# Kernel optimization log

Measured on AMD Instinct MI355X. Metric: run time of the kernel, lower is better.

The kernel has to match this reference:

```python
import functools
import jax
import jax.numpy as jnp
from jax import lax

D_MODEL = 2048
BATCH = 2
SEQ = 4096
DEPTH = 2
DEC_BATCH = 8
DEC_SEQ = 4
PAST_LEN = 16384
PAGE_SIZE = 128

N_BRANCH = 4
BRANCH_W = D_MODEL // 4
A_W = BRANCH_W
A_GROUPS = 4
A_GW = A_W // A_GROUPS
CHUNK = 128
B_HEADS = 4
B_HD = BRANCH_W // B_HEADS
Q_BLOCK = 128
B_BIAS_INIT = -6.0
C_W = BRANCH_W
C_HD = 64
C_HEADS = C_W // C_HD
C_RW = 64
C_RA = 64
C_RG = 128
C_SHIFT = 3 * C_W + C_RW + C_RA + C_RG
D_W = BRANCH_W
CONV_K = 31
FFN_HIDDEN = -(-8 * D_MODEL // (3 * 256)) * 256

IN_SPLITS = [2 * A_W, 2 * A_W + 3 * BRANCH_W, 2 * A_W + 3 * BRANCH_W + C_SHIFT, 2 * A_W + 3 * BRANCH_W + C_SHIFT + 2 * D_W]
IN_W = 2 * A_W + 3 * BRANCH_W + C_SHIFT + 2 * D_W + N_BRANCH * D_MODEL
C_SPLITS = [C_W, 2 * C_W, 3 * C_W, 3 * C_W + C_RW, 3 * C_W + C_RW + C_RA]
RMS_EPS = 1e-6
LN_EPS = 1e-5
GN_EPS = 64e-5
F32 = jnp.float32


def rmsnorm(x, g):
    xf = x.astype(F32)
    y = xf * lax.rsqrt(jnp.mean(xf * xf, axis=-1, keepdims=True) + RMS_EPS)
    return (y * g.astype(F32)).astype(x.dtype)


def layernorm(x, g, b):
    xf = x.astype(F32)
    xc = xf - jnp.mean(xf, axis=-1, keepdims=True)
    var = jnp.mean(xc * xc, axis=-1, keepdims=True)
    return (xc * lax.rsqrt(var + LN_EPS) * g.astype(F32) + b.astype(F32)).astype(x.dtype)


def gmlp_branch(p_a, ln_g, ln_b, ws, bs, w_o):
    bsz, L, _ = p_a.shape
    z = jax.nn.gelu(p_a)
    u, v = jnp.split(z, 2, axis=-1)
    v = layernorm(v, ln_g, ln_b)
    c = min(L, CHUNK)
    causal = jnp.tril(jnp.ones((c, c), dtype=bool))
    w = jnp.where(causal, ws[:, :c, :c], jnp.zeros((), ws.dtype)).astype(v.dtype)
    vb = v.reshape(bsz, L // c, c, A_GROUPS, A_GW)
    s = jnp.einsum('gts,bnsgc->bntgc', w, vb) + bs[:, :c].T.astype(v.dtype)[None, None, :, :, None]
    y = (u * s.reshape(bsz, L, A_W)) @ w_o
    return y, v


def sb_attend(q, k, v, bias, q_pos, k_pos):
    z = jnp.einsum('bqhd,bkhd->bhqk', q, k).astype(F32) * (B_HD ** -0.5) + bias.astype(F32)[None, :, None, None]
    vis = k_pos[None, :] < q_pos[:, None]
    log_1m = jnp.where(vis, jax.nn.log_sigmoid(-z), 0.0)
    between = lax.cumsum(log_1m, axis=3, reverse=True) - log_1m
    att = jnp.where(vis, jnp.exp(jax.nn.log_sigmoid(z) + between), 0.0)
    return jnp.einsum('bhqk,bkhd->bqhd', att.astype(v.dtype), v)


def sb_prompt(q, k, v, bias):
    bsz, L, H, Dh = q.shape
    nb = L // Q_BLOCK
    qb = jnp.moveaxis(q.reshape(bsz, nb, Q_BLOCK, H, Dh), 1, 0)
    k_pos = jnp.arange(L)

    def one_block(args):
        q_blk, i = args
        return sb_attend(q_blk, k, v, bias, i * Q_BLOCK + jnp.arange(Q_BLOCK), k_pos)

    o = lax.map(one_block, (qb, jnp.arange(nb)))
    return jnp.moveaxis(o, 0, 1).reshape(bsz, L, H, Dh)


def sb_sample(q, k, v, bias, k_past=None, v_past=None):
    P = k_past.shape[1]
    L = q.shape[1]
    k_all = jnp.concatenate([k_past.astype(k.dtype), k], axis=1)
    v_all = jnp.concatenate([v_past.astype(v.dtype), v], axis=1)
    return sb_attend(q, k_all, v_all, bias, P + jnp.arange(L), jnp.arange(P + L))


def wkv_scan(s0, r, w, k, v, kk, a):
    seq = tuple(jnp.moveaxis(t, 1, 0) for t in (r, w, k, v, kk, a))

    def step(s, inp):
        r_t, w_t, k_t, v_t, kk_t, a_t = inp
        s_kk = jnp.einsum('bhvk,bhk->bhv', s, kk_t)
        s = s * w_t[:, :, None, :] - s_kk[..., None] * (kk_t * a_t)[:, :, None, :] + v_t[..., None] * k_t[:, :, None, :]
        return s, jnp.einsum('bhvk,bhk->bhv', s, r_t)

    s, o = lax.scan(step, s0.astype(F32), seq)
    return s, jnp.moveaxis(o, 0, 1)


def rwkv_branch(p_c, shift0, wkv0, mu, w0, w_up, a0, a_up, g_up, k_k, k_a, r_k, gn_g, gn_b, w_o):
    bsz, L, _ = p_c.shape
    pc = p_c.astype(F32)
    prev = jnp.concatenate([shift0.astype(F32)[:, None], pc[:, :-1]], axis=1)
    xs = pc + (prev - pc) * mu.astype(F32)
    r, k, v, xw, xa, xg = jnp.split(xs, C_SPLITS, axis=-1)
    w_log = -jax.nn.softplus(-(w0 + jnp.tanh(xw) @ w_up)) - 0.5
    decay = jnp.exp(-jnp.exp(w_log))
    a = jax.nn.sigmoid(a0 + xa @ a_up)
    g = jax.nn.sigmoid(xg) @ g_up
    hs = (bsz, L, C_HEADS, C_HD)
    kk = (k * k_k).reshape(hs)
    kk = kk * lax.rsqrt(jnp.maximum(jnp.sum(kk * kk, axis=-1, keepdims=True), 1e-24))
    k = k * (1.0 + (a - 1.0) * k_a)
    r, k, v, decay, a = (t.reshape(hs) for t in (r, k, v, decay, a))
    s, o = wkv_scan(wkv0, r, decay, k, v, kk, a)
    oc = o - jnp.mean(o, axis=-1, keepdims=True)
    o = oc * lax.rsqrt(jnp.mean(oc * oc, axis=-1, keepdims=True) + GN_EPS)
    o = o.reshape(bsz, L, C_W) * gn_g + gn_b
    o = o + (jnp.sum(r * k * r_k, axis=-1, keepdims=True) * v).reshape(bsz, L, C_W)
    y = (o * g) @ w_o
    return y.astype(p_c.dtype), s.astype(wkv0.dtype), p_c[:, -1]


def conv_branch(p_d, conv0, conv_w, conv_b, ln_g, ln_b, w_o):
    val, gate = jnp.split(p_d, 2, axis=-1)
    z = val * jax.nn.sigmoid(gate)
    zc = jnp.concatenate([conv0.astype(z.dtype), z], axis=1)
    y = lax.conv_general_dilated(zc, conv_w[:, None, :].astype(z.dtype), window_strides=(1,), padding='VALID',
                                 dimension_numbers=('NWC', 'WIO', 'NWC'), feature_group_count=D_W)
    y = jax.nn.silu(layernorm(y + conv_b.astype(z.dtype), ln_g, ln_b))
    return y @ w_o, zc[:, -(CONV_K - 1):]


def trunk_layer(x, lp, attend, shift0, wkv0, conv0):
    bsz, L, _ = x.shape
    h = rmsnorm(x, lp['norm_mix'])
    p = h @ lp['w_in']
    p_a, p_b, p_c, p_d, p_g = jnp.split(p, IN_SPLITS, axis=-1)
    y_a, v_a = gmlp_branch(p_a, lp['a_ln_g'], lp['a_ln_b'], lp['a_ws'], lp['a_bs'], lp['a_out'])
    q, k, v = jnp.split(p_b, 3, axis=-1)
    hs = (bsz, L, B_HEADS, B_HD)
    q = rmsnorm(q.reshape(hs), lp['b_qn'])
    k = rmsnorm(k.reshape(hs), lp['b_kn'])
    v = v.reshape(hs)
    y_b = attend(q, k, v, lp['b_bias']).reshape(bsz, L, BRANCH_W) @ lp['b_out']
    y_c, wkv1, shift1 = rwkv_branch(p_c, shift0, wkv0, lp['c_mu'], lp['c_w0'], lp['c_w_up'], lp['c_a0'], lp['c_a_up'],
                                    lp['c_g_up'], lp['c_k_k'], lp['c_k_a'], lp['c_r_k'], lp['c_gn_g'], lp['c_gn_b'], lp['c_out'])
    y_d, conv1 = conv_branch(p_d, conv0, lp['d_conv_w'], lp['d_conv_b'], lp['d_ln_g'], lp['d_ln_b'], lp['d_out'])
    gates = jax.nn.sigmoid(p_g.astype(F32)).reshape(bsz, L, N_BRANCH, D_MODEL)
    branches = jnp.stack([y_a, y_b, y_c, y_d], axis=2).astype(F32)
    merged = jnp.sum(gates * branches, axis=2).astype(x.dtype)
    x = x + merged @ lp['w_mix_out']
    h2 = rmsnorm(x, lp['norm_ffn'])
    x = x + (jax.nn.silu(h2 @ lp['f_gate']) * (h2 @ lp['f_up'])) @ lp['f_down']
    return x, k, v, wkv1, shift1, conv1, v_a


def setup_inputs(seed: int = 0) -> dict:
    key = jax.random.key(seed)
    ks = iter(jax.random.split(key, 48))
    nrm = lambda shape, scale: jax.random.normal(next(ks), shape, F32) * scale
    gain = lambda shape: 1.0 + 0.02 * jax.random.normal(next(ks), shape, F32)
    n_pages = PAST_LEN // PAGE_SIZE
    n_used = DEC_BATCH * n_pages
    n_phys = n_used + n_used // 4
    page_table = jax.random.permutation(next(ks), n_phys)[:n_used].reshape(DEC_BATCH, n_pages).astype(jnp.int32)
    return {
        'x_prompt': nrm((BATCH, SEQ, D_MODEL), 1.0),
        'x_sample': nrm((DEC_BATCH, DEC_SEQ, D_MODEL), 1.0),
        'cache_k': nrm((DEPTH, n_phys, PAGE_SIZE, B_HEADS, B_HD), 1.0),
        'cache_v': nrm((DEPTH, n_phys, PAGE_SIZE, B_HEADS, B_HD), 1.0),
        'page_table': page_table,
        'state_wkv': nrm((DEPTH, DEC_BATCH, C_HEADS, C_HD, C_HD), 0.3),
        'state_shift': nrm((DEPTH, DEC_BATCH, C_SHIFT), 1.0),
        'state_conv': nrm((DEPTH, DEC_BATCH, CONV_K - 1, D_W), 0.5),
        'norm_mix': gain((DEPTH, D_MODEL)),
        'w_in': nrm((DEPTH, D_MODEL, IN_W), D_MODEL ** -0.5),
        'a_ln_g': gain((DEPTH, A_W)),
        'a_ln_b': nrm((DEPTH, A_W), 0.02),
        'a_ws': nrm((DEPTH, A_GROUPS, CHUNK, CHUNK), CHUNK ** -0.5),
        'a_bs': 1.0 + nrm((DEPTH, A_GROUPS, CHUNK), 0.1),
        'a_out': nrm((DEPTH, A_W, D_MODEL), A_W ** -0.5),
        'b_qn': gain((DEPTH, B_HD)),
        'b_kn': gain((DEPTH, B_HD)),
        'b_bias': B_BIAS_INIT + nrm((DEPTH, B_HEADS), 0.1),
        'b_out': nrm((DEPTH, BRANCH_W, D_MODEL), BRANCH_W ** -0.5),
        'c_mu': jax.random.uniform(next(ks), (DEPTH, C_SHIFT), F32),
        'c_w0': nrm((DEPTH, C_W), 0.5),
        'c_w_up': nrm((DEPTH, C_RW, C_W), 0.5 * C_RW ** -0.5),
        'c_a0': nrm((DEPTH, C_W), 0.5),
        'c_a_up': nrm((DEPTH, C_RA, C_W), 0.5 * C_RA ** -0.5),
        'c_g_up': nrm((DEPTH, C_RG, C_W), C_RG ** -0.5),
        'c_k_k': 0.85 + nrm((DEPTH, C_W), 0.05),
        'c_k_a': 1.0 + nrm((DEPTH, C_W), 0.05),
        'c_r_k': nrm((DEPTH, C_HEADS, C_HD), 0.1),
        'c_gn_g': gain((DEPTH, C_W)),
        'c_gn_b': nrm((DEPTH, C_W), 0.02),
        'c_out': nrm((DEPTH, C_W, D_MODEL), C_W ** -0.5),
        'd_conv_w': nrm((DEPTH, CONV_K, D_W), CONV_K ** -0.5),
        'd_conv_b': nrm((DEPTH, D_W), 0.02),
        'd_ln_g': gain((DEPTH, D_W)),
        'd_ln_b': nrm((DEPTH, D_W), 0.02),
        'd_out': nrm((DEPTH, D_W, D_MODEL), D_W ** -0.5),
        'w_mix_out': nrm((DEPTH, D_MODEL, D_MODEL), D_MODEL ** -0.5),
        'norm_ffn': gain((DEPTH, D_MODEL)),
        'f_gate': nrm((DEPTH, D_MODEL, FFN_HIDDEN), D_MODEL ** -0.5),
        'f_up': nrm((DEPTH, D_MODEL, FFN_HIDDEN), D_MODEL ** -0.5),
        'f_down': nrm((DEPTH, FFN_HIDDEN, D_MODEL), FFN_HIDDEN ** -0.5),
    }


def reference(x_prompt, x_sample, cache_k, cache_v, page_table, state_wkv, state_shift, state_conv,
              norm_mix, w_in, a_ln_g, a_ln_b, a_ws, a_bs, a_out, b_qn, b_kn, b_bias, b_out,
              c_mu, c_w0, c_w_up, c_a0, c_a_up, c_g_up, c_k_k, c_k_a, c_r_k, c_gn_g, c_gn_b, c_out,
# ... rest of the reference not shown
```

## Files before the change

### kernel.hip

```cpp
#include <hip/hip_runtime.h>
#include <cstdio>
#include <cstdint>

#define LAS __attribute__((address_space(3)))
typedef unsigned short bf16;
typedef short bf16x8 __attribute__((ext_vector_type(8)));
typedef float f32x4 __attribute__((ext_vector_type(4)));
typedef float f32x16 __attribute__((ext_vector_type(16)));
typedef float f32x2 __attribute__((ext_vector_type(2)));
typedef unsigned u32x4 __attribute__((ext_vector_type(4)));
typedef unsigned u32x2 __attribute__((ext_vector_type(2)));
typedef const __attribute__((address_space(4))) float cfloat;

constexpr int D = 2048, SEQ = 4096, NL = 2, NSB = 8, NST = 4, NPAGES = 128, NPHYS = 1280;
constexpr int BW = 512, FF = 5632, INW = 13568, NPRE = 5376, NGATE = 8192, CSHIFT = 1792;
constexpr int MP = 8192, MS = 32, MR = 8224, MPAD = 8448;
constexpr int PA0 = 0, PB0 = 1024, PC0 = 2560, PD0 = 4352;
constexpr float LOG2E = 1.4426950408889634f;

constexpr size_t O_Y = 0, O_KP = 16842752, O_VP = 25231360, O_KS = 33619968, O_VS = 33652736, O_WP = 33685504, O_WS = 33816576,
                 O_SHP = 34340864, O_SHS = 34348032, O_CP = 34376704, O_CS = 34438144, O_GV = 34683904, O_END = 34716672;

constexpr size_t al(size_t x) { return (x + 1048575) & ~(size_t)1048575; }
constexpr size_t WS_CTL = 0, CTL_BYTES = 1048576;
// ... 225 lines not shown
                for (int m = 0; m < 4; ++m) { bf16_t* rowp = G + (size_t)(row0 + ai * HALF + m * 16) * NGATE + col0;
                    const float sc = scv[ai][m];
#pragma unroll
                    for (int bj = 0; bj < 2; ++bj) { const f32x4 v0 = acc[ai][bj][m][0] * sc, v1 = acc[ai][bj][m][1] * sc;
                        u32x4 w; w.x = cvt_pk_bf16(sigmoidf_(v0[0]), sigmoidf_(v0[1])); w.y = cvt_pk_bf16(sigmoidf_(v0[2]), sigmoidf_(v0[3]));
                        w.z = cvt_pk_bf16(sigmoidf_(v1[0]), sigmoidf_(v1[1])); w.w = cvt_pk_bf16(sigmoidf_(v1[2]), sigmoidf_(v1[3]));
                        *(u32x4*)(rowp + bj * HALF) = w; } }
        }
    }
};
__device__ __forceinline__ f32x4 bf4lo(u32x4 g) { return (f32x4){__builtin_bit_cast(float, g.x << 16), __builtin_bit_cast(float, g.x & 0xffff0000u), __builtin_bit_cast(float, g.y << 16), __builtin_bit_cast(float, g.y & 0xffff0000u)}; }
__device__ __forceinline__ f32x4 bf4hi(u32x4 g) { return (f32x4){__builtin_bit_cast(float, g.z << 16), __builtin_bit_cast(float, g.z & 0xffff0000u), __builtin_bit_cast(float, g.w << 16), __builtin_bit_cast(float, g.w & 0xffff0000u)}; }
struct EpiMerge {
    const bf16_t* G; bf16_t* MB;
    __device__ __forceinline__ void operator()(const f32x4 (&acc)[2][1][4][2], f32x4 (&mr)[2][4][2], const Unit& u, int wr, int wc, int fr, int fq) const {
        const int row0 = u.pm * BM + wr * 64 + fr, col0 = u.pn * HALF + wc * 32 + 8 * fq;
        u32x4 gv[2][4];
#pragma unroll
        for (int ai = 0; ai < 2; ++ai)
#pragma unroll
            for (int m = 0; m < 4; ++m) gv[ai][m] = *(const u32x4*)(G + (size_t)(row0 + ai * HALF + m * 16) * NGATE + (size_t)u.pb * D + col0);
#pragma unroll
        for (int ai = 0; ai < 2; ++ai)
#pragma unroll
            for (int m = 0; m < 4; ++m) {
                const f32x4 p0 = acc[ai][0][m][0] * bf4lo(gv[ai][m]), p1 = acc[ai][0][m][1] * bf4hi(gv[ai][m]);
                if (u.pb == 0) { mr[ai][m][0] = p0; mr[ai][m][1] = p1; } else { mr[ai][m][0] += p0; mr[ai][m][1] += p1; }
                if (u.pb == 3) { const f32x4 v0 = mr[ai][m][0], v1 = mr[ai][m][1];
                    u32x4 w; w.x = cvt_pk_bf16(v0[0], v0[1]); w.y = cvt_pk_bf16(v0[2], v0[3]); w.z = cvt_pk_bf16(v1[0], v1[1]); w.w = cvt_pk_bf16(v1[2], v1[3]);
                    *(u32x4*)(MB + (size_t)(row0 + ai * HALF + m * 16) * D + col0) = w; } }
    }
};
struct EpiRes {
    const float* r0; float* out; bf16_t* Hn; const float* gn; float* rs;
    __device__ __forceinline__ void operator()(const f32x4 (&acc)[2][2][4][2], const Unit& u, int wr, int wc, int fr, int fq) const {
        const int row0 = u.pm * BM + wr * 64 + fr, col0 = u.pn * BM + wc * 32 + 8 * fq;
        f32x4 gv[2][2];
        if (Hn) {
#pragma unroll
            for (int bj = 0; bj < 2; ++bj) { gv[bj][0] = *(const f32x4*)(gn + col0 + bj * HALF); gv[bj][1] = *(const f32x4*)(gn + col0 + bj * HALF + 4); } }
#pragma unroll
        for (int aih = 0; aih < 4; ++aih) { const int ai = aih >> 1, m0 = (aih & 1) * 2;
            f32x4 rv[4][2][2];
#pragma unroll
            for (int m = m0; m < m0 + 2; ++m) { const float* rp = r0 + (size_t)(row0 + ai * HALF + m * 16) * D + col0;
#pragma unroll
                for (int bj = 0; bj < 2; ++bj) { rv[m][bj][0] = *(const f32x4*)(rp + bj * HALF); rv[m][bj][1] = *(const f32x4*)(rp + bj * HALF + 4); } }
#pragma unroll
            for (int m = m0; m < m0 + 2; ++m) { const int row = row0 + ai * HALF + m * 16;
                float ss = 0.f;
#pragma unroll
                for (int bj = 0; bj < 2; ++bj) { const f32x4 v0 = acc[ai][bj][m][0] + rv[m][bj][0], v1 = acc[ai][bj][m][1] + rv[m][bj][1];
                    float* op = out + (size_t)row * D + col0 + bj * HALF; *(f32x4*)op = v0; *(f32x4*)(op + 4) = v1;
                    if (Hn) { ss += (v0[0] * v0[0] + v0[1] * v0[1]) + (v0[2] * v0[2] + v0[3] * v0[3]) + (v1[0] * v1[0] + v1[1] * v1[1]) + (v1[2] * v1[2] + v1[3] * v1[3]);
                        const f32x4 h0 = v0 * gv[bj][0], h1 = v1 * gv[bj][1];
                        u32x4 w; w.x = cvt_pk_bf16(h0[0], h0[1]); w.y = cvt_pk_bf16(h0[2], h0[3]); w.z = cvt_pk_bf16(h1[0], h1[1]); w.w = cvt_pk_bf16(h1[2], h1[3]);
                        *(u32x4*)(Hn + (size_t)row * D + col0 + bj * HALF) = w; } }
                if (Hn) { ss += __shfl_xor(ss, 16); ss += __shfl_xor(ss, 32); if (fq == 0) (void)__hip_atomic_fetch_add(rs + row, ss, __ATOMIC_RELAXED, __HIP_MEMORY_SCOPE_AGENT); }
            }
        }
    }
};
struct EpiGU {
    bf16_t* HID; const float* rs;
    __device__ __forceinline__ void operator()(const f32x4 (&acc)[2][2][4][2], const Unit& u, int wr, int wc, int fr, int fq) const {
        const int row0 = u.pm * BM + wr * 64 + fr, col0 = u.pn * HALF + wc * 32 + 8 * fq;
        float scv[2][4];
#pragma unroll
        for (int ai = 0; ai < 2; ++ai)
#pragma unroll
            for (int m = 0; m < 4; ++m) scv[ai][m] = rs[row0 + ai * HALF + m * 16];
#pragma unroll
        for (int ai = 0; ai < 2; ++ai)
#pragma unroll
            for (int m = 0; m < 4; ++m) { const size_t row = (size_t)(row0 + ai * HALF + m * 16);
                const float sc = 1.0f / sqrtf(scv[ai][m] * (1.0f / D) + 1e-6f);
                const f32x4 g0 = acc[ai][0][m][0] * sc, g1 = acc[ai][0][m][1] * sc, u0 = acc[ai][1][m][0] * sc, u1 = acc[ai][1][m][1] * sc;
                float o[8];
#pragma unroll
                for (int j = 0; j < 4; ++j) { o[j] = g0[j] * sigmoidf_(g0[j]) * u0[j]; o[4 + j] = g1[j] * sigmoidf_(g1[j]) * u1[j]; }
                u32x4 w; w.x = cvt_pk_bf16(o[0], o[1]); w.y = cvt_pk_bf16(o[2], o[3]); w.z = cvt_pk_bf16(o[4], o[5]); w.w = cvt_pk_bf16(o[6], o[7]);
                *(u32x4*)(HID + row * FF + col0) = w; }
    }
};
}

#define XB_TMO      128
#define XB_XCNT(j)  (256  + 64 * (j))
#define XB_XSUB(j)  (1280 + 64 * (j))
// ... 32 lines not shown
    if (threadIdx.x == 0) {
        unsigned* bar = b.bar;
        __builtin_amdgcn_s_waitcnt(0);
        unsigned nloc = b.st[0], nx = b.st[1];
        if (nloc == 0u) { xcd_barrier_complete(bar, b.x, nloc, nx); b.st[0] = nloc; b.st[1] = nx; }
        const unsigned old = xb_add(&bar[XB_XSUB(b.x)], 1u);
        const unsigned gen = old / nloc;
        if (old + 1u == (gen + 1u) * nloc) {
            __builtin_amdgcn_fence(__ATOMIC_RELEASE, "agent");
            asm volatile("s_waitcnt vmcnt(0)" ::: "memory");
            const unsigned og = xb_add(&bar[XB_TOP], 1u);
            const unsigned tg = og / nx;
            if (og + 1u == (tg + 1u) * nx) xb_add(&bar[XB_TOPGEN], 1u);
            else XB_SPIN(xb_ld(&bar[XB_TOPGEN]) == tg, bar);
            __builtin_amdgcn_fence(__ATOMIC_ACQUIRE, "agent");
            xb_add(&bar[XB_XGEN(b.x)], 1u);
            asm volatile("s_waitcnt vmcnt(0)" ::: "memory");
        } else {
            XB_SPIN(xb_ld(&bar[XB_XGEN(b.x)]) == gen, bar);
            __builtin_amdgcn_fence(__ATOMIC_ACQUIRE, "agent");
            asm volatile("s_waitcnt vmcnt(0)" ::: "memory");
        }
    }
    __syncthreads();
}

struct Args { const GAS1 void* in[41]; GAS1 float* out; GAS1 unsigned char* ws; int ph_lo, ph_hi, li, pad; };
struct Frame {
    LAS unsigned char* lds;
    int tid, lane, wave, vcu, G;
};
constexpr int NW = 8;

__device__ __forceinline__ void cvt_item(const float* W, int N, bf16* WT, int Kd, int k0, int n0, int drow0, int kd0, LAS float* scr, int lane) {
    const int lr = lane >> 4, lc = (lane & 15) * 4;
    f32x4 v[16];
#pragma unroll
    for (int i = 0; i < 16; ++i) v[i] = __builtin_nontemporal_load((const f32x4*)(W + (size_t)(k0 + 4 * i + lr) * N + n0 + lc));
#pragma unroll
    for (int i = 0; i < 16; ++i) { LAS float* s = scr + (4 * i + lr) * 65 + lc; s[0] = v[i][0]; s[1] = v[i][1]; s[2] = v[i][2]; s[3] = v[i][3]; }
    LDS_WAIT(); asm volatile("" ::: "memory");
    const int c = lane & 7;
#pragma unroll
    for (int j = 0; j < 8; ++j) { const int n = (lane >> 3) + 8 * j; const LAS float* s = scr + (8 * c) * 65 + n;
        u32x4 o; o.x = pk2(s[0 * 65], s[1 * 65]); o.y = pk2(s[2 * 65], s[3 * 65]); o.z = pk2(s[4 * 65], s[5 * 65]); o.w = pk2(s[6 * 65], s[7 * 65]);
        *(u32x4*)(WT + (size_t)(drow0 + n) * Kd + kd0 + 8 * c) = o; }
    LDS_WAIT(); asm volatile("" ::: "memory");
}
__device__ __forceinline__ void p0_convert(Frame& F, const Args& a) {
    LAS float* scr = (LAS float*)(F.lds + F.wave * 16640);
    const int gw = F.vcu * NW + F.wave, NGW = F.G * NW;
    constexpr int I_IN = 32 * 212, I_BO = 8 * 32, I_MIX = 32 * 32, I_G = 32 * 88, I_DN = 88 * 32, I_LW = 8, I_LG = 16;
    constexpr int PER_L = I_IN + 4 * I_BO + I_MIX + 2 * I_G + I_DN + 2 * I_LW + I_LG;
    for (int it = gw; it < NL * PER_L; it += NGW) {
        const int l = it / PER_L; int r = it % PER_L;
        unsigned char* ws = ((unsigned char*)a.ws);
        if (r < I_IN) { const int kb = r / 212, nb = r % 212; cvt_item((const float*)a.in[9] + (size_t)l * D * INW, INW, (bf16*)(ws + WS_WIN + l * SZ_WIN), D, kb * 64, nb * 64, nb * 64, kb * 64, scr, F.lane); continue; } r -= I_IN;
        if (r < 4 * I_BO) { const int b = r / I_BO, q = r % I_BO, kb = q / 32, nb = q % 32; const int idx = (b == 0) ? 14 : (b == 1) ? 18 : (b == 2) ? 30 : 35;
            cvt_item((const float*)a.in[idx] + (size_t)l * BW * D, D, (bf16*)(ws + WS_WBO + l * SZ_WBO) + (size_t)b * D * BW, BW, kb * 64, nb * 64, nb * 64, kb * 64, scr, F.lane); continue; } r -= 4 * I_BO;
        if (r < I_MIX) { const int kb = r / 32, nb = r % 32; cvt_item((const float*)a.in[36] + (size_t)l * D * D, D, (bf16*)(ws + WS_WMIX + l * SZ_WMIX), D, kb * 64, nb * 64, nb * 64, kb * 64, scr, F.lane); continue; } r -= I_MIX;
        if (r < 2 * I_G) { const int up = r / I_G, q = r % I_G, kb = q / 88, nb = q % 88, n0 = nb * 64;
            cvt_item((const float*)a.in[up ? 39 : 38] + (size_t)l * D * FF, FF, (bf16*)(ws + WS_WGU + l * SZ_WGU), D, kb * 64, n0, (n0 / 128) * 256 + up * 128 + (n0 % 128), kb * 64, scr, F.lane); continue; } r -= 2 * I_G;
        if (r < I_DN) { const int kb = r / 32, nb = r % 32; cvt_item((const float*)a.in[40] + (size_t)l * FF * D, D, (bf16*)(ws + WS_WDN + l * SZ_WDN), FF, kb * 64, nb * 64, nb * 64, kb * 64, scr, F.lane); continue; } r -= I_DN;
        bf16* lw = (bf16*)(ws + WS_LW + l * SZ_LW);
        if (r < I_LW) { cvt_item((const float*)a.in[21] + (size_t)l * 64 * 512, 512, lw, 256, 0, r * 64, r * 64, 0, scr, F.lane); continue; } r -= I_LW;
        if (r < I_LW) { cvt_item((const float*)a.in[23] + (size_t)l * 64 * 512, 512, lw, 256, 0, r * 64, r * 64, 64, scr, F.lane); continue; } r -= I_LW;
        { const int kb = r / 8, nb = r % 8; cvt_item((const float*)a.in[24] + (size_t)l * 128 * 512, 512, lw, 256, kb * 64, nb * 64, nb * 64, 128 + kb * 64, scr, F.lane); }
    }
}

__device__ __forceinline__ void norm_phase(Frame& F, const float* s0, const float* s1, const float* gain, bf16* H) {
    const int gw = F.vcu * NW + F.wave, NGW = F.G * NW;
    f32x4 gv[8];
#pragma unroll
    for (int j = 0; j < 8; ++j) gv[j] = *(const f32x4*)(gain + (j * 64 + F.lane) * 4);
    for (int m = gw; m < MPAD; m += NGW) {
        u32x2* o = (u32x2*)(H + (size_t)m * D) + F.lane;
        if (m >= MR) {
#pragma unroll
            for (int j = 0; j < 8; ++j) o[64 * j] = (u32x2){0u, 0u};
            continue; }
        const f32x4* xr = (const f32x4*)((m < MP) ? s0 + (size_t)m * D : s1 + (size_t)(m - MP) * D) + F.lane;
        f32x4 v[8]; float ss = 0.f;
#pragma unroll
        for (int j = 0; j < 8; ++j) { v[j] = xr[64 * j]; ss += (v[j][0] * v[j][0] + v[j][1] * v[j][1]) + (v[j][2] * v[j][2] + v[j][3] * v[j][3]); }
        const float rs = 1.0f / sqrtf(wave_sum(ss) * (1.0f / D) + 1e-6f);
#pragma unroll
        for (int j = 0; j < 8; ++j) { const f32x4 y = v[j] * rs * gv[j]; o[64 * j] = (u32x2){pk2(y[0], y[1]), pk2(y[2], y[3])}; }
    }
}

__device__ __forceinline__ void gmlp_item(Frame& F, const Args& a, int l, int chunk, int g, const bf16* P, bf16* ACTA) {
    LAS bf16* Vt = (LAS bf16*)F.lds;
    const int lane = F.lane, w = F.wave;
    const float* lng = (const float*)a.in[10] + l * 512; const float* lnb = (const float*)a.in[11] + l * 512;
    const float* ws_ = (const float*)a.in[12] + (size_t)(l * 4 + g) * 128 * 128; const float* bs = (const float*)a.in[13] + (l * 4 + g) * 128;
    const int row0 = chunk * 128;
    f32x4 uv[8]; float btv[8];
    { const int li_ = lane & 15, q_ = lane >> 4, c0_ = 128 * g + 16 * w + 4 * q_;
#pragma unroll
      for (int tt = 0; tt < 8; ++tt) { const int t = 16 * tt + li_; uv[tt] = ldb4(P + (size_t)(row0 + t) * NPRE + PA0 + c0_); btv[tt] = bs[t]; } }
    const int myj = g >> 1, mylo = (g & 1) * 32;
    const f32x4 lgv = *(const f32x4*)(lng + myj * 256 + 4 * lane), lbv = *(const f32x4*)(lnb + myj * 256 + 4 * lane);
#pragma unroll 1
    for (int i0 = 0; i0 < 16; i0 += 8) {
        f32x4 xa[8], xb[8];
#pragma unroll
        for (int i = 0; i < 8; ++i) { const bf16* pr = P + (size_t)(row0 + w * 16 + i0 + i) * NPRE + PA0 + 512; xa[i] = ldb4(pr + 4 * lane); xb[i] = ldb4(pr + 256 + 4 * lane); }
#pragma unroll
        for (int i = 0; i < 8; ++i) {
            const int s = w * 16 + i0 + i; f32x4 x0 = xa[i], x1 = xb[i];
#pragma unroll
            for (int j = 0; j < 4; ++j) { x0[j] = gelu_tanh(x0[j]); x1[j] = gelu_tanh(x1[j]); }
            const float mean = wave_sum((x0[0] + x0[1]) + (x0[2] + x0[3]) + (x1[0] + x1[1]) + (x1[2] + x1[3])) * (1.f / 512.f);
            x0 -= mean; x1 -= mean;
            const float var = wave_sum((x0[0] * x0[0] + x0[1] * x0[1]) + (x0[2] * x0[2] + x0[3] * x0[3]) + (x1[0] * x1[0] + x1[1] * x1[1]) + (x1[2] * x1[2] + x1[3] * x1[3])) * (1.f / 512.f);
            const float rstd = 1.0f / sqrtf(var + 1e-5f);
            const f32x4 xm = myj ? x1 : x0;
            if ((lane >> 5) == (g & 1)) {
                const int cl = 4 * (lane - mylo);
#pragma unroll
// ... 676 lines not shown
        }
    }
#pragma unroll 1
    for (int hs = 1; hs >= 0; --hs) {
        float tv[2][32];
#pragma unroll
        for (int g = 0; g < 2; ++g)
#pragma unroll
            for (int sg = 0; sg < 32; ++sg) tv[g][sg] = TSEG[(size_t)(sb * 64 + hs * 32 + sg) * 16 + qi * 4 + g * 2 + hh];
#pragma unroll
        for (int g = 0; g < 2; ++g) { float c = carry[g];
#pragma unroll
            for (int sg = 31; sg >= 0; --sg) { const float t = tv[g][sg]; tv[g][sg] = c; c *= t; }
            carry[g] = c; }
#pragma unroll
        for (int sb8 = 0; sb8 < 4; ++sb8) {
            f32x4 ov[2][8];
#pragma unroll
            for (int g = 0; g < 2; ++g)
#pragma unroll
                for (int j = 0; j < 8; ++j) { const int seg = hs * 32 + sb8 * 8 + j; ov[g][j] = *(const f32x4*)(OSEG + ((size_t)(sb * 64 + seg) * 16 + qi * 4 + g * 2 + hh) * 128 + 4 * (lane & 31)); }
#pragma unroll
            for (int g = 0; g < 2; ++g)
#pragma unroll
                for (int j = 0; j < 8; ++j) O[g] += ov[g][j] * tv[g][sb8 * 8 + j];
        }
    }
    bf16* op = ACTB + (size_t)(MP + sb * 4 + qi) * BW;
#pragma unroll
    for (int g = 0; g < 2; ++g) *(u32x2*)(op + g * 256 + 4 * lane) = (u32x2){pk2(O[g][0], O[g][1]), pk2(O[g][2], O[g][3])};
}

template <int MODE>
__device__ __forceinline__ void skinny_rows(Frame& F, const bf16* A, size_t sA, const bf16* Bt, size_t sB, int K, const bf16* G, bf16* MB, const float* res, float* out, bf16* Hn, const float* gn, float* rs) {
    constexpr int NBR = (MODE == 0) ? 4 : 1;
    const int u = F.vcu; if (u >= 256) return;
    const int rt = u & 1, ct = u >> 1, lane = F.lane, li = lane & 15, q = lane >> 4, w = F.wave;
    LAS f32x4* red = (LAS f32x4*)F.lds;
    f32x4 acc[NBR];
    const int nks = K / 32;
#pragma unroll
    for (int b = 0; b < NBR; ++b) {
        acc[b] = (f32x4){0.f, 0.f, 0.f, 0.f};
        const bf16* ap = A + (size_t)b * sA + (size_t)(MP + 16 * rt + li) * K + 8 * q;
        const bf16* bp = Bt + (size_t)b * sB + (size_t)(16 * ct + li) * K + 8 * q;
#pragma unroll 4
        for (int ks = w; ks < nks; ks += 8) {
            const bf16x8 av = *(const bf16x8*)(ap + 32 * ks), bv = *(const bf16x8*)(bp + 32 * ks);
            acc[b] = __builtin_amdgcn_mfma_f32_16x16x32_bf16(bv, av, acc[b], 0, 0, 0);
        }
        red[(w * NBR + b) * 64 + lane] = acc[b];
    }
    LDS_WAIT(); __syncthreads();
    if (w == 0) {
        const int row = MP + 16 * rt + li, col = 16 * ct + 4 * q;
        f32x4 tot = (f32x4){0.f, 0.f, 0.f, 0.f};
#pragma unroll
        for (int b = 0; b < NBR; ++b) {
            f32x4 v = red[b * 64 + lane];
#pragma unroll
            for (int j = 1; j < 8; ++j) v += red[(j * NBR + b) * 64 + lane];
            if (MODE == 0) { const u32x2 gw = *(const u32x2*)(G + (size_t)row * NGATE + (size_t)b * D + col);
                const f32x4 gf = (f32x4){__builtin_bit_cast(float, gw.x << 16), __builtin_bit_cast(float, gw.x & 0xffff0000u), __builtin_bit_cast(float, gw.y << 16), __builtin_bit_cast(float, gw.y & 0xffff0000u)};
                tot += v * gf; }
            else tot += v;
        }
        if (MODE == 0) *(u32x2*)(MB + (size_t)row * D + col) = (u32x2){pk2(tot[0], tot[1]), pk2(tot[2], tot[3])};
        else { const f32x4 v = *(const f32x4*)(res + (size_t)(row - MP) * D + col) + tot; *(f32x4*)(out + (size_t)(row - MP) * D + col) = v;
            if (Hn) { const f32x4 h = v * *(const f32x4*)(gn + col); *(u32x2*)(Hn + (size_t)row * D + col) = (u32x2){pk2(h[0], h[1]), pk2(h[2], h[3])};
                float ss = (v[0] * v[0] + v[1] * v[1]) + (v[2] * v[2] + v[3] * v[3]); ss += __shfl_xor(ss, 16); ss += __shfl_xor(ss, 32);
                if (q == 0) (void)__hip_atomic_fetch_add(rs + row, ss, __ATOMIC_RELAXED, __HIP_MEMORY_SCOPE_AGENT); } }
    }
    __syncthreads();
}

constexpr int NPH = 1 + NL * 11;
__global__ void __launch_bounds__(512, 2) mk_fwd(Args args) {
    extern __shared__ __attribute__((aligned(16))) unsigned char lds_raw[];
    Frame F; F.lds = (LAS unsigned char*)lds_raw; F.tid = threadIdx.x; F.lane = F.tid & 63; F.wave = __builtin_amdgcn_readfirstlane(F.tid >> 6);
    F.G = gridDim.x; { const int bx = blockIdx.x; F.vcu = (F.G % 8 == 0) ? (bx % 8) * (F.G / 8) + bx / 8 : bx; }
    unsigned char* ws = (unsigned char*)args.ws;
    volatile LAS unsigned* MISC = (volatile LAS unsigned*)(F.lds + LDS_CTL_OFF);
    for (int u = F.tid; u < (LDS_BYTES - LDS_CTL_OFF) / 4; u += 512) ((LAS unsigned*)(F.lds + LDS_CTL_OFF))[u] = 0u;
    __syncthreads();
    const bool single = (args.ph_hi - args.ph_lo) > 1;
    XcdBarrier bar; bar.bar = (unsigned*)(ws + WS_CTL) + CW_BAR; bar.x = 0; bar.st = nullptr;
    if (single) bar = xcd_barrier_post((unsigned*)(ws + WS_CTL) + CW_BAR, MISC + 8);
    const int lo = args.ph_lo, hi = args.ph_hi; const int sel = args.li ? args.li : 0xff;
#ifndef PH_MASK
#define PH_MASK 0xFFFu
#endif
#define IN(k) (lo <= (k) && (k) < hi)
#define EN(x) (((PH_MASK) >> (x)) & 1u)
#define SEAM(k) do { if (IN(k) && IN((k) + 1)) xcd_barrier(bar); } while (0)

#define PH_PTRS GAS1 unsigned char* wsg_ = args.ws; int lp = l; asm volatile("" : "+s"(wsg_), "+s"(lp)); unsigned char* wsp = (unsigned char*)wsg_; Frame Fp = F; asm volatile("" : "+v"(Fp.tid), "+v"(Fp.lane), "+s"(Fp.wave), "+s"(Fp.vcu)); \
    bf16* H = (bf16*)(wsp + WS_H); bf16* P = (bf16*)(wsp + WS_P); bf16* G = (bf16*)(wsp + WS_G); bf16* ACT = (bf16*)(wsp + WS_ACT); float* MF = (float*)(wsp + WS_MF); bf16* MB = (bf16*)(wsp + WS_MB); \
    float* X1 = (float*)(wsp + WS_X1); bf16* HID = (bf16*)(wsp + WS_HID); float* XL = (float*)(wsp + WS_XL); bf16* QB = (bf16*)(wsp + WS_QB); bf16* KB = (bf16*)(wsp + WS_KB); bf16* VT = (bf16*)(wsp + WS_VT); float* QS = (float*)(wsp + WS_QS); \
    (void)H; (void)P; (void)G; (void)ACT; (void)MF; (void)MB; (void)X1; (void)HID; (void)XL; (void)QB; (void)KB; (void)VT; (void)QS;

    if (IN(0) && EN(11)) { const int l = 0; PH_PTRS; p0_convert(Fp, args); norm_phase(Fp, (const float*)args.in[0], (const float*)args.in[1], (const float*)args.in[8], H); }
    SEAM(0);
    for (int l = 0; l < NL; ++l) {
        const int pb = 1 + l * 11;
        if (IN(pb + 0) && EN(0)) { PH_PTRS;
            pg8::Gemm g{H, (const bf16*)(wsp + WS_WIN + lp * SZ_WIN), MPAD, INW, D, 0, 0}; pg8::StaticOrder S; S.init(MPAD, INW, F.G, (int)blockIdx.x);
            pg8::EpiIn E{P, G, lp > 0 ? (const float*)((unsigned*)(wsp + WS_CTL) + CW_RS + ((lp - 1) * 2 + 1) * MPAD) : nullptr};
            pg8::gemm_phase<pg8::EpiIn, pg8::StaticOrder, true>(Fp.tid, Fp.lds, g, S, E);
        }
        SEAM(pb + 0);
        if (IN(pb + 1) && EN(1)) {
            constexpr int N_C = 257, N_A = 257, N_D = 264, N_B = 257;
            unsigned* qctr = (unsigned*)(ws + WS_CTL) + CW_Q + 64 * (l * 16 + 0);
            volatile LAS int* qslot = (volatile LAS int*)(F.lds + LDS_CTL_OFF + 64);
            int it = F.vcu;
            while (it < N_C + N_A + N_D + N_B) {
                int nx = 0; if (F.tid == 0) nx = 256 + (int)__hip_atomic_fetch_add(qctr, 1u, __ATOMIC_RELAXED, __HIP_MEMORY_SCOPE_AGENT);
                int r = it; PH_PTRS;
                if (r < N_C) { if (sel & 1) cprep_item(Fp, args, lp, r, P, wsp); }
                else if ((r -= N_C) < N_A) { if (sel & 4) { if (r < 256) gmlp_item(Fp, args, lp, r >> 2, r & 3, P, ACT); else gmlp_sample_item(Fp, args, lp, P, ACT); } }
                else if ((r -= N_A) < N_D) { if (sel & 2) dconv_item(Fp, args, lp, r, P, ACT + (size_t)3 * MPAD * BW); }
                else { r -= N_D; if (sel & 8) bprep_item(Fp, args, lp, r, P, QB, KB, VT, QS); }
                if (F.tid == 0) *qslot = nx;
                __syncthreads(); it = __builtin_amdgcn_readfirstlane(*qslot); __syncthreads();
            }
        }
        SEAM(pb + 1);
        if (IN(pb + 2) && EN(2)) {
            for (int it = F.vcu; it < 256; it += F.G) {
                PH_PTRS;
                if (sel & 1) scan_item(Fp, lp, it, wsp);
            }
        }
        SEAM(pb + 2);
// ... 17 lines not shown
                            const float b2 = ((const float*)args.in[17])[lp * 4 + (bh & 3)] * LOG2E;
                            bf16* AO = ACT + (size_t)1 * MPAD * BW;
                            int qt, kb_lo, nkb; f32x4* part = nullptr; float* tp = nullptr;
                            if (pi < 8) { qt = 15 - pi; kb_lo = 0; nkb = 2 * qt + 2; }
                            else if (pi >= 40) { qt = 47 - pi; kb_lo = 0; nkb = 2 * qt + 2; }
                            else { qt = 31 - ((pi - 8) >> 1); const int right = (pi - 8) & 1, q16 = qt - 16; kb_lo = right ? qt + 1 : 0; nkb = qt + 1;
                                part = (f32x4*)(wsp + WS_OPART) + ((size_t)((bh * 16 + q16) * 2 + right)) * 4096;
                                if (right) tp = (float*)(wsp + WS_TPART) + (size_t)(bh * 16 + q16) * 512; }
                            attn_unit(Fp, bh >> 2, bh & 3, qt, kb_lo, nkb, QB, KB, VT, AO, b2, part, tp);
                        } else {
                            if (!(sel & 4)) continue;
                            const int di = 4 * blk + (pos == 1 ? 0 : pos == 2 ? 1 : pos == 4 ? 2 : 3);
                            decode_item(Fp, args, lp, bh * 64 + di, wsp);
                        }
                    }
                }
            }
        }
        SEAM(pb + 3);
        if (IN(pb + 4) && EN(4)) {
            for (int it = F.vcu; it < 256 + 8; it += F.G) {
                PH_PTRS;
                if (it < 256) { fixup_item(Fp, args, lp, it, wsp, ACT + (size_t)2 * MPAD * BW); __syncthreads(); }
                else if (it < 260) cpost_sample_item(Fp, args, lp, it - 256, wsp, ACT + (size_t)2 * MPAD * BW);
                else decode_combine_item(Fp, args, lp, it - 260, wsp, ACT + (size_t)1 * MPAD * BW);
            }
            { const int ci = 255 - F.vcu; if (ci < 128) { PH_PTRS; attn_combine_item(Fp, ci, wsp, ACT + (size_t)1 * MPAD * BW); } }
        }
        SEAM(pb + 4);
        if (IN(pb + 5) && EN(5)) { PH_PTRS;
            pg8::Gemm g{ACT, (const bf16*)(wsp + WS_WBO + lp * SZ_WBO), MP, D, BW, (size_t)MPAD * BW, (size_t)D * BW}; pg8::MergeOrder S; S.so.initn(MP / 256, D / 128, F.G, (int)blockIdx.x);
            pg8::EpiMerge E{G, MB};
            pg8::gemm_phase<pg8::EpiMerge, pg8::MergeOrder, true, 1>(Fp.tid, Fp.lds, g, S, E);
            skinny_rows<0>(Fp, ACT, (size_t)MPAD * BW, (const bf16*)(wsp + WS_WBO + lp * SZ_WBO), (size_t)D * BW, BW, G, MB, nullptr, nullptr, nullptr, nullptr, nullptr);
        }
        SEAM(pb + 5);
        if (IN(pb + 6) && EN(6)) { PH_PTRS;
            const float* xin0 = lp == 0 ? (const float*)args.in[0] : XL; const float* xin1 = lp == 0 ? (const float*)args.in[1] : XL + (size_t)MP * D;
            pg8::Gemm g{MB, (const bf16*)(wsp + WS_WMIX + lp * SZ_WMIX), MP, D, D, 0, 0}; pg8::StaticOrder S; S.init(MP, D, F.G, (int)blockIdx.x);
            float* rsp = (float*)((unsigned*)(wsp + WS_CTL) + CW_RS + (lp * 2 + 0) * MPAD); const float* gnp = (const float*)args.in[37] + lp * D;
            pg8::EpiRes E{xin0, X1, H, gnp, rsp};
            pg8::gemm_phase<pg8::EpiRes, pg8::StaticOrder, true>(Fp.tid, Fp.lds, g, S, E);
            skinny_rows<1>(Fp, MB, 0, (const bf16*)(wsp + WS_WMIX + lp * SZ_WMIX), 0, D, nullptr, nullptr, xin1, X1 + (size_t)MP * D, H, gnp, rsp);
        }
        SEAM(pb + 6);
        if (IN(pb + 8) && EN(8)) { PH_PTRS;
            pg8::Gemm g{H, (const bf16*)(wsp + WS_WGU + lp * SZ_WGU), MPAD, 2 * FF, D, 0, 0}; pg8::StaticOrder S; S.init(MPAD, 2 * FF, F.G, (int)blockIdx.x);
            pg8::EpiGU E{HID, (const float*)((unsigned*)(wsp + WS_CTL) + CW_RS + (lp * 2 + 0) * MPAD)};
            pg8::gemm_phase<pg8::EpiGU, pg8::StaticOrder, true>(Fp.tid, Fp.lds, g, S, E);
        }
        SEAM(pb + 8);
        if (IN(pb + 9) && EN(9)) { PH_PTRS;
            float* yout = lp == NL - 1 ? ((float*)args.out) + O_Y : XL;
            pg8::Gemm g{HID, (const bf16*)(wsp + WS_WDN + lp * SZ_WDN), MP, D, FF, 0, 0}; pg8::StaticOrder S; S.init(MP, D, F.G, (int)blockIdx.x);
            const bool nxt = lp + 1 < NL; float* rsp = (float*)((unsigned*)(wsp + WS_CTL) + CW_RS + (lp * 2 + 1) * MPAD); const float* gnp = (const float*)args.in[8] + (nxt ? lp + 1 : 0) * D;
            pg8::EpiRes E{X1, yout, nxt ? H : nullptr, gnp, rsp};
            pg8::gemm_phase<pg8::EpiRes, pg8::StaticOrder, true>(Fp.tid, Fp.lds, g, S, E);
            skinny_rows<1>(Fp, HID, 0, (const bf16*)(wsp + WS_WDN + lp * SZ_WDN), 0, FF, nullptr, nullptr, X1 + (size_t)MP * D, yout + (size_t)MP * D, nxt ? H : nullptr, gnp, rsp);
        }
        if (l + 1 < NL) SEAM(pb + 9);
    }
#undef IN
#undef SEAM
}

#ifndef MK_PER_PHASE
#define MK_PER_PHASE 0
#endif
extern "C" void kernel_launch(void* const* d_in, const int* in_sizes, int n_in, void* d_out, int out_size, void* d_ws, size_t ws_size, hipStream_t stream) {
    static int grid = 0;
    if (grid == 0) {
        if (n_in != 41 || (size_t)out_size != O_END || ws_size < WS_END) { fprintf(stderr, "kernel_launch: unexpected shapes: n_in %d out %d ws %zu (need %zu)\n", n_in, out_size, ws_size, (size_t)WS_END); grid = -1; return; }
        int dev = 0, cus = 0, per_cu = 0;
        if (hipGetDevice(&dev) != hipSuccess || hipDeviceGetAttribute(&cus, hipDeviceAttributeMultiprocessorCount, dev) != hipSuccess) { grid = -1; return; }
        if (hipFuncSetAttribute((const void*)mk_fwd, hipFuncAttributeMaxDynamicSharedMemorySize, LDS_BYTES) != hipSuccess) { fprintf(stderr, "kernel_launch: hipFuncSetAttribute failed\n"); grid = -1; return; }
        if (hipOccupancyMaxActiveBlocksPerMultiprocessor(&per_cu, (const void*)mk_fwd, 512, LDS_BYTES) != hipSuccess || per_cu < 1) fprintf(stderr, "kernel_launch: occupancy query reports %d\n", per_cu);
        (void)hipGetLastError();
        grid = cus;
        if (grid != 256) fprintf(stderr, "kernel_launch: %d CUs (built for 256)\n", grid);
    }
    if (grid < 0) return;
    (void)hipMemsetAsync((char*)d_ws + WS_CTL, 0, CTL_BYTES, stream);
    Args a{};
    for (int i = 0; i < 41; ++i) a.in[i] = (const GAS1 void*)d_in[i];
    a.out = (GAS1 float*)d_out; a.ws = (GAS1 unsigned char*)d_ws; a.li = 0; a.pad = 0;
#ifndef MAX_PH
#define MAX_PH NPH
#endif
#if MK_PER_PHASE
    for (int p = 0; p < MAX_PH; ++p) { a.ph_lo = p; a.ph_hi = p + 1; hipLaunchKernelGGL(mk_fwd, dim3(grid), dim3(512), LDS_BYTES, stream, a); }
#else
// ... 10 lines not shown
```

Before: 3.272 ms.

## Fold RMSNorm gains into weights and keep residual stream in bf16 buffer H

The pre-norm gain vectors are multiplied into the input-projection and gate/up weight rows during the one-time bf16 weight conversion, so the norm and residual epilogues no longer load or apply gains. The residual stream between phases is now read back from the bf16 buffer H (which holds the unnormalised sum) instead of fp32 X1/XL copies. This removes the fp32 residual writes and reads for intermediate layers, cutting epilogue memory traffic. In exchange the residual is rounded to bf16 at each step, and H is read and written in place by the same phase, which could be a race if tiles overlap and changes numerics relative to the fp32 residual path.

```diff
diff --git a/kernel.hip b/kernel.hip
--- a/kernel.hip
+++ b/kernel.hip
@@ -281,29 +281,38 @@
     }
 };
 struct EpiRes {
-    const float* r0; float* out; bf16_t* Hn; const float* gn; float* rs;
+    const void* r0; int rb16; float* out; bf16_t* Hn; float* rs;
     __device__ __forceinline__ void operator()(const f32x4 (&acc)[2][2][4][2], const Unit& u, int wr, int wc, int fr, int fq) const {
         const int row0 = u.pm * BM + wr * 64 + fr, col0 = u.pn * BM + wc * 32 + 8 * fq;
-        f32x4 gv[2][2];
-        if (Hn) {
-#pragma unroll
-            for (int bj = 0; bj < 2; ++bj) { gv[bj][0] = *(const f32x4*)(gn + col0 + bj * HALF); gv[bj][1] = *(const f32x4*)(gn + col0 + bj * HALF + 4); } }
 #pragma unroll
         for (int aih = 0; aih < 4; ++aih) { const int ai = aih >> 1, m0 = (aih & 1) * 2;
             f32x4 rv[4][2][2];
-#pragma unroll
-            for (int m = m0; m < m0 + 2; ++m) { const float* rp = r0 + (size_t)(row0 + ai * HALF + m * 16) * D + col0;
-#pragma unroll
-                for (int bj = 0; bj < 2; ++bj) { rv[m][bj][0] = *(const f32x4*)(rp + bj * HALF); rv[m][bj][1] = *(const f32x4*)(rp + bj * HALF + 4); } }
+            if (rb16) {
+                u32x4 rw[2][2];
+#pragma unroll
+                for (int m = m0; m < m0 + 2; ++m)
+#pragma unroll
+                    for (int bj = 0; bj < 2; ++bj) rw[m - m0][bj] = *(const u32x4*)((const bf16_t*)r0 + (size_t)(row0 + ai * HALF + m * 16) * D + col0 + bj * HALF);
+#pragma unroll
+                for (int m = m0; m < m0 + 2; ++m)
+#pragma unroll
+                    for (int bj = 0; bj < 2; ++bj) { const u32x4 x = rw[m - m0][bj];
+                        rv[m][bj][0] = (f32x4){__builtin_bit_cast(float, x.x << 16), __builtin_bit_cast(float, x.x & 0xffff0000u), __builtin_bit_cast(float, x.y << 16), __builtin_bit_cast(float, x.y & 0xffff0000u)};
+                        rv[m][bj][1] = (f32x4){__builtin_bit_cast(float, x.z << 16), __builtin_bit_cast(float, x.z & 0xffff0000u), __builtin_bit_cast(float, x.w << 16), __builtin_bit_cast(float, x.w & 0xffff0000u)}; }
+            } else {
+#pragma unroll
+                for (int m = m0; m < m0 + 2; ++m) { const float* rp = (const float*)r0 + (size_t)(row0 + ai * HALF + m * 16) * D + col0;
+#pragma unroll
+                    for (int bj = 0; bj < 2; ++bj) { rv[m][bj][0] = *(const f32x4*)(rp + bj * HALF); rv[m][bj][1] = *(const f32x4*)(rp + bj * HALF + 4); } }
+            }
 #pragma unroll
             for (int m = m0; m < m0 + 2; ++m) { const int row = row0 + ai * HALF + m * 16;
                 float ss = 0.f;
 #pragma unroll
                 for (int bj = 0; bj < 2; ++bj) { const f32x4 v0 = acc[ai][bj][m][0] + rv[m][bj][0], v1 = acc[ai][bj][m][1] + rv[m][bj][1];
-                    float* op = out + (size_t)row * D + col0 + bj * HALF; *(f32x4*)op = v0; *(f32x4*)(op + 4) = v1;
+                    if (out) { float* op = out + (size_t)row * D + col0 + bj * HALF; *(f32x4*)op = v0; *(f32x4*)(op + 4) = v1; }
                     if (Hn) { ss += (v0[0] * v0[0] + v0[1] * v0[1]) + (v0[2] * v0[2] + v0[3] * v0[3]) + (v1[0] * v1[0] + v1[1] * v1[1]) + (v1[2] * v1[2] + v1[3] * v1[3]);
-                        const f32x4 h0 = v0 * gv[bj][0], h1 = v1 * gv[bj][1];
-                        u32x4 w; w.x = cvt_pk_bf16(h0[0], h0[1]); w.y = cvt_pk_bf16(h0[2], h0[3]); w.z = cvt_pk_bf16(h1[0], h1[1]); w.w = cvt_pk_bf16(h1[2], h1[3]);
+                        u32x4 w; w.x = cvt_pk_bf16(v0[0], v0[1]); w.y = cvt_pk_bf16(v0[2], v0[3]); w.z = cvt_pk_bf16(v1[0], v1[1]); w.w = cvt_pk_bf16(v1[2], v1[3]);
                         *(u32x4*)(Hn + (size_t)row * D + col0 + bj * HALF) = w; } }
                 if (Hn) { ss += __shfl_xor(ss, 16); ss += __shfl_xor(ss, 32); if (fq == 0) (void)__hip_atomic_fetch_add(rs + row, ss, __ATOMIC_RELAXED, __HIP_MEMORY_SCOPE_AGENT); }
             }
@@ -402,11 +411,14 @@
 };
 constexpr int NW = 8;
 
-__device__ __forceinline__ void cvt_item(const float* W, int N, bf16* WT, int Kd, int k0, int n0, int drow0, int kd0, LAS float* scr, int lane) {
+__device__ __forceinline__ void cvt_item(const float* W, int N, bf16* WT, int Kd, int k0, int n0, int drow0, int kd0, LAS float* scr, int lane, const float* gk = nullptr) {
     const int lr = lane >> 4, lc = (lane & 15) * 4;
     f32x4 v[16];
 #pragma unroll
     for (int i = 0; i < 16; ++i) v[i] = __builtin_nontemporal_load((const f32x4*)(W + (size_t)(k0 + 4 * i + lr) * N + n0 + lc));
+    if (gk) {
+#pragma unroll
+        for (int i = 0; i < 16; ++i) v[i] *= gk[k0 + 4 * i + lr]; }
 #pragma unroll
     for (int i = 0; i < 16; ++i) { LAS float* s = scr + (4 * i + lr) * 65 + lc; s[0] = v[i][0]; s[1] = v[i][1]; s[2] = v[i][2]; s[3] = v[i][3]; }
     LDS_WAIT(); asm volatile("" ::: "memory");
@@ -425,12 +437,12 @@
     for (int it = gw; it < NL * PER_L; it += NGW) {
         const int l = it / PER_L; int r = it % PER_L;
         unsigned char* ws = ((unsigned char*)a.ws);
-        if (r < I_IN) { const int kb = r / 212, nb = r % 212; cvt_item((const float*)a.in[9] + (size_t)l * D * INW, INW, (bf16*)(ws + WS_WIN + l * SZ_WIN), D, kb * 64, nb * 64, nb * 64, kb * 64, scr, F.lane); continue; } r -= I_IN;
+        if (r < I_IN) { const int kb = r / 212, nb = r % 212; cvt_item((const float*)a.in[9] + (size_t)l * D * INW, INW, (bf16*)(ws + WS_WIN + l * SZ_WIN), D, kb * 64, nb * 64, nb * 64, kb * 64, scr, F.lane, (const float*)a.in[8] + l * D); continue; } r -= I_IN;
         if (r < 4 * I_BO) { const int b = r / I_BO, q = r % I_BO, kb = q / 32, nb = q % 32; const int idx = (b == 0) ? 14 : (b == 1) ? 18 : (b == 2) ? 30 : 35;
             cvt_item((const float*)a.in[idx] + (size_t)l * BW * D, D, (bf16*)(ws + WS_WBO + l * SZ_WBO) + (size_t)b * D * BW, BW, kb * 64, nb * 64, nb * 64, kb * 64, scr, F.lane); continue; } r -= 4 * I_BO;
         if (r < I_MIX) { const int kb = r / 32, nb = r % 32; cvt_item((const float*)a.in[36] + (size_t)l * D * D, D, (bf16*)(ws + WS_WMIX + l * SZ_WMIX), D, kb * 64, nb * 64, nb * 64, kb * 64, scr, F.lane); continue; } r -= I_MIX;
         if (r < 2 * I_G) { const int up = r / I_G, q = r % I_G, kb = q / 88, nb = q % 88, n0 = nb * 64;
-            cvt_item((const float*)a.in[up ? 39 : 38] + (size_t)l * D * FF, FF, (bf16*)(ws + WS_WGU + l * SZ_WGU), D, kb * 64, n0, (n0 / 128) * 256 + up * 128 + (n0 % 128), kb * 64, scr, F.lane); continue; } r -= 2 * I_G;
+            cvt_item((const float*)a.in[up ? 39 : 38] + (size_t)l * D * FF, FF, (bf16*)(ws + WS_WGU + l * SZ_WGU), D, kb * 64, n0, (n0 / 128) * 256 + up * 128 + (n0 % 128), kb * 64, scr, F.lane, (const float*)a.in[37] + l * D); continue; } r -= 2 * I_G;
         if (r < I_DN) { const int kb = r / 32, nb = r % 32; cvt_item((const float*)a.in[40] + (size_t)l * FF * D, D, (bf16*)(ws + WS_WDN + l * SZ_WDN), FF, kb * 64, nb * 64, nb * 64, kb * 64, scr, F.lane); continue; } r -= I_DN;
         bf16* lw = (bf16*)(ws + WS_LW + l * SZ_LW);
         if (r < I_LW) { cvt_item((const float*)a.in[21] + (size_t)l * 64 * 512, 512, lw, 256, 0, r * 64, r * 64, 0, scr, F.lane); continue; } r -= I_LW;
@@ -439,11 +451,8 @@
     }
 }
 
-__device__ __forceinline__ void norm_phase(Frame& F, const float* s0, const float* s1, const float* gain, bf16* H) {
+__device__ __forceinline__ void norm_phase(Frame& F, const float* s0, const float* s1, bf16* H) {
     const int gw = F.vcu * NW + F.wave, NGW = F.G * NW;
-    f32x4 gv[8];
-#pragma unroll
-    for (int j = 0; j < 8; ++j) gv[j] = *(const f32x4*)(gain + (j * 64 + F.lane) * 4);
     for (int m = gw; m < MPAD; m += NGW) {
         u32x2* o = (u32x2*)(H + (size_t)m * D) + F.lane;
         if (m >= MR) {
@@ -456,7 +465,7 @@
         for (int j = 0; j < 8; ++j) { v[j] = xr[64 * j]; ss += (v[j][0] * v[j][0] + v[j][1] * v[j][1]) + (v[j][2] * v[j][2] + v[j][3] * v[j][3]); }
         const float rs = 1.0f / sqrtf(wave_sum(ss) * (1.0f / D) + 1e-6f);
 #pragma unroll
-        for (int j = 0; j < 8; ++j) { const f32x4 y = v[j] * rs * gv[j]; o[64 * j] = (u32x2){pk2(y[0], y[1]), pk2(y[2], y[3])}; }
+        for (int j = 0; j < 8; ++j) { const f32x4 y = v[j] * rs; o[64 * j] = (u32x2){pk2(y[0], y[1]), pk2(y[2], y[3])}; }
     }
 }
 
@@ -1199,7 +1208,7 @@
 }
 
 template <int MODE>
-__device__ __forceinline__ void skinny_rows(Frame& F, const bf16* A, size_t sA, const bf16* Bt, size_t sB, int K, const bf16* G, bf16* MB, const float* res, float* out, bf16* Hn, const float* gn, float* rs) {
+__device__ __forceinline__ void skinny_rows(Frame& F, const bf16* A, size_t sA, const bf16* Bt, size_t sB, int K, const bf16* G, bf16* MB, const void* res, int rb16, float* out, bf16* Hn, float* rs) {
     constexpr int NBR = (MODE == 0) ? 4 : 1;
     const int u = F.vcu; if (u >= 256) return;
     const int rt = u & 1, ct = u >> 1, lane = F.lane, li = lane & 15, q = lane >> 4, w = F.wave;
@@ -1233,8 +1242,12 @@
             else tot += v;
         }
         if (MODE == 0) *(u32x2*)(MB + (size_t)row * D + col) = (u32x2){pk2(tot[0], tot[1]), pk2(tot[2], tot[3])};
-        else { const f32x4 v = *(const f32x4*)(res + (size_t)(row - MP) * D + col) + tot; *(f32x4*)(out + (size_t)(row - MP) * D + col) = v;
-            if (Hn) { const f32x4 h = v * *(const f32x4*)(gn + col); *(u32x2*)(Hn + (size_t)row * D + col) = (u32x2){pk2(h[0], h[1]), pk2(h[2], h[3])};
+        else { f32x4 rv;
+            if (rb16) { const u32x2 x = *(const u32x2*)((const bf16*)res + (size_t)row * D + col);
+                rv = (f32x4){__builtin_bit_cast(float, x.x << 16), __builtin_bit_cast(float, x.x & 0xffff0000u), __builtin_bit_cast(float, x.y << 16), __builtin_bit_cast(float, x.y & 0xffff0000u)}; }
+            else rv = *(const f32x4*)((const float*)res + (size_t)(row - MP) * D + col);
+            const f32x4 v = rv + tot; if (out) *(f32x4*)(out + (size_t)(row - MP) * D + col) = v;
+            if (Hn) { *(u32x2*)(Hn + (size_t)row * D + col) = (u32x2){pk2(v[0], v[1]), pk2(v[2], v[3])};
                 float ss = (v[0] * v[0] + v[1] * v[1]) + (v[2] * v[2] + v[3] * v[3]); ss += __shfl_xor(ss, 16); ss += __shfl_xor(ss, 32);
                 if (q == 0) (void)__hip_atomic_fetch_add(rs + row, ss, __ATOMIC_RELAXED, __HIP_MEMORY_SCOPE_AGENT); } }
     }
@@ -1266,7 +1279,7 @@
     float* X1 = (float*)(wsp + WS_X1); bf16* HID = (bf16*)(wsp + WS_HID); float* XL = (float*)(wsp + WS_XL); bf16* QB = (bf16*)(wsp + WS_QB); bf16* KB = (bf16*)(wsp + WS_KB); bf16* VT = (bf16*)(wsp + WS_VT); float* QS = (float*)(wsp + WS_QS); \
     (void)H; (void)P; (void)G; (void)ACT; (void)MF; (void)MB; (void)X1; (void)HID; (void)XL; (void)QB; (void)KB; (void)VT; (void)QS;
 
-    if (IN(0) && EN(11)) { const int l = 0; PH_PTRS; p0_convert(Fp, args); norm_phase(Fp, (const float*)args.in[0], (const float*)args.in[1], (const float*)args.in[8], H); }
+    if (IN(0) && EN(11)) { const int l = 0; PH_PTRS; p0_convert(Fp, args); norm_phase(Fp, (const float*)args.in[0], (const float*)args.in[1], H); }
     SEAM(0);
     for (int l = 0; l < NL; ++l) {
         const int pb = 1 + l * 11;
@@ -1350,16 +1363,16 @@
             pg8::Gemm g{ACT, (const bf16*)(wsp + WS_WBO + lp * SZ_WBO), MP, D, BW, (size_t)MPAD * BW, (size_t)D * BW}; pg8::MergeOrder S; S.so.initn(MP / 256, D / 128, F.G, (int)blockIdx.x);
             pg8::EpiMerge E{G, MB};
             pg8::gemm_phase<pg8::EpiMerge, pg8::MergeOrder, true, 1>(Fp.tid, Fp.lds, g, S, E);
-            skinny_rows<0>(Fp, ACT, (size_t)MPAD * BW, (const bf16*)(wsp + WS_WBO + lp * SZ_WBO), (size_t)D * BW, BW, G, MB, nullptr, nullptr, nullptr, nullptr, nullptr);
+            skinny_rows<0>(Fp, ACT, (size_t)MPAD * BW, (const bf16*)(wsp + WS_WBO + lp * SZ_WBO), (size_t)D * BW, BW, G, MB, nullptr, 0, nullptr, nullptr, nullptr);
         }
         SEAM(pb + 5);
         if (IN(pb + 6) && EN(6)) { PH_PTRS;
-            const float* xin0 = lp == 0 ? (const float*)args.in[0] : XL; const float* xin1 = lp == 0 ? (const float*)args.in[1] : XL + (size_t)MP * D;
+            const void* xin0 = lp == 0 ? (const void*)(const float*)args.in[0] : (const void*)H; const void* xin1 = lp == 0 ? (const void*)(const float*)args.in[1] : (const void*)H;
             pg8::Gemm g{MB, (const bf16*)(wsp + WS_WMIX + lp * SZ_WMIX), MP, D, D, 0, 0}; pg8::StaticOrder S; S.init(MP, D, F.G, (int)blockIdx.x);
-            float* rsp = (float*)((unsigned*)(wsp + WS_CTL) + CW_RS + (lp * 2 + 0) * MPAD); const float* gnp = (const float*)args.in[37] + lp * D;
-            pg8::EpiRes E{xin0, X1, H, gnp, rsp};
+            float* rsp = (float*)((unsigned*)(wsp + WS_CTL) + CW_RS + (lp * 2 + 0) * MPAD);
+            pg8::EpiRes E{xin0, lp != 0, nullptr, H, rsp};
             pg8::gemm_phase<pg8::EpiRes, pg8::StaticOrder, true>(Fp.tid, Fp.lds, g, S, E);
-            skinny_rows<1>(Fp, MB, 0, (const bf16*)(wsp + WS_WMIX + lp * SZ_WMIX), 0, D, nullptr, nullptr, xin1, X1 + (size_t)MP * D, H, gnp, rsp);
+            skinny_rows<1>(Fp, MB, 0, (const bf16*)(wsp + WS_WMIX + lp * SZ_WMIX), 0, D, nullptr, nullptr, xin1, lp != 0, nullptr, H, rsp);
         }
         SEAM(pb + 6);
         if (IN(pb + 8) && EN(8)) { PH_PTRS;
@@ -1369,12 +1382,12 @@
         }
         SEAM(pb + 8);
         if (IN(pb + 9) && EN(9)) { PH_PTRS;
-            float* yout = lp == NL - 1 ? ((float*)args.out) + O_Y : XL;
+            const bool nxt = lp + 1 < NL; float* yout = nxt ? nullptr : ((float*)args.out) + O_Y;
             pg8::Gemm g{HID, (const bf16*)(wsp + WS_WDN + lp * SZ_WDN), MP, D, FF, 0, 0}; pg8::StaticOrder S; S.init(MP, D, F.G, (int)blockIdx.x);
-            const bool nxt = lp + 1 < NL; float* rsp = (float*)((unsigned*)(wsp + WS_CTL) + CW_RS + (lp * 2 + 1) * MPAD); const float* gnp = (const float*)args.in[8] + (nxt ? lp + 1 : 0) * D;
-            pg8::EpiRes E{X1, yout, nxt ? H : nullptr, gnp, rsp};
+            float* rsp = (float*)((unsigned*)(wsp + WS_CTL) + CW_RS + (lp * 2 + 1) * MPAD);
+            pg8::EpiRes E{H, 1, yout, nxt ? H : nullptr, rsp};
             pg8::gemm_phase<pg8::EpiRes, pg8::StaticOrder, true>(Fp.tid, Fp.lds, g, S, E);
-            skinny_rows<1>(Fp, HID, 0, (const bf16*)(wsp + WS_WDN + lp * SZ_WDN), 0, FF, nullptr, nullptr, X1 + (size_t)MP * D, yout + (size_t)MP * D, nxt ? H : nullptr, gnp, rsp);
+            skinny_rows<1>(Fp, HID, 0, (const bf16*)(wsp + WS_WDN + lp * SZ_WDN), 0, FF, nullptr, nullptr, H, 1, nxt ? nullptr : yout + (size_t)MP * D, nxt ? H : nullptr, rsp);
         }
         if (l + 1 < NL) SEAM(pb + 9);
     }
```

Result: no change. 3.216 ms (-1.7%).
